# Performance work log

Measured on AMD Instinct MI355X. Metric: run time of the kernel, lower is better.

The kernel has to match this reference:

```python
import math
import jax, jax.numpy as jnp
from jax import lax
import numpy as np

D_MODEL = 1024
BATCH = 2
SEQ = 8192
DEPTH = 1

SSD_EXPAND = 2
D_INNER = SSD_EXPAND * D_MODEL
SSD_HEAD_DIM = 64
SSD_HEADS = D_INNER // SSD_HEAD_DIM
SSD_GROUPS = 4
D_STATE = 128
CONV_WIDTH = 4
SSD_CHUNK = 128
D_XBC = D_INNER + 2 * SSD_GROUPS * D_STATE
DIFF_HEADS = 8
DIFF_HEAD_DIM = 64
DIFF_V_DIM = 2 * DIFF_HEAD_DIM
DIFF_QK = DIFF_HEADS * 2 * DIFF_HEAD_DIM
DIFF_V = DIFF_HEADS * DIFF_V_DIM
Q_BLOCK = 128
MEM_LEN = 256
MEM_HEADS = 4
MEM_HEAD_DIM = D_MODEL // MEM_HEADS
PEER_HEADS = 8
PEER_N_KEYS = 128
PEER_N_EXPERTS = PEER_N_KEYS * PEER_N_KEYS
PEER_D_KEY = 256
PEER_HALF = PEER_D_KEY // 2
PEER_TOPK = 16
PEER_BLOCK = 128
ALPHA = (2 * DEPTH) ** 0.25
BETA = (8 * DEPTH) ** -0.25
LN_EPS = 1e-5
RMS_EPS = 1e-5
D_IN_PROJ = D_INNER + D_XBC + SSD_HEADS + 2 * DIFF_QK + DIFF_V + 2 * D_MODEL


def _split_cols(h):
    sizes = (D_INNER, D_XBC, SSD_HEADS, DIFF_QK, DIFF_QK, DIFF_V, D_MODEL, D_MODEL)
    offs = np.cumsum(sizes)[:-1].tolist()
    return jnp.split(h, offs, axis=-1)


def layer_norm(x, g, b):
    xf = x.astype(jnp.float32)
    mu = jnp.mean(xf, axis=-1, keepdims=True)
    var = jnp.mean(jnp.square(xf - mu), axis=-1, keepdims=True)
    return ((xf - mu) * lax.rsqrt(var + LN_EPS) * g + b).astype(x.dtype)


def rms_norm(x, w):
    xf = x.astype(jnp.float32)
    xf = xf * lax.rsqrt(jnp.mean(jnp.square(xf), axis=-1, keepdims=True) + RMS_EPS)
    return (xf * w).astype(x.dtype)


def causal_dwconv(x, w, b):
    y = lax.conv_general_dilated(
        x, w[:, None, :], window_strides=(1,), padding=[(CONV_WIDTH - 1, 0)],
        dimension_numbers=("NWC", "WIO", "NWC"), feature_group_count=x.shape[-1])
    return y + b


def ssd_chunked(X, dtA, Bm, Cm):
    b, l, h, p = X.shape
    g, n = Bm.shape[2], Bm.shape[3]
    e = h // g
    c = l // SSD_CHUNK
    L = SSD_CHUNK
    X = X.reshape(b, c, L, g, e, p)
    A = dtA.astype(jnp.float32).reshape(b, c, L, g, e)
    Bm = Bm.reshape(b, c, L, g, n)
    Cm = Cm.reshape(b, c, L, g, n)
    Acs = jnp.cumsum(A, axis=2)
    AcsT = jnp.moveaxis(Acs, 2, -1)
    seg = AcsT[..., :, None] - AcsT[..., None, :]
    tril = jnp.tril(jnp.ones((L, L), dtype=bool))
    decay = jnp.exp(jnp.where(tril, seg, -jnp.inf))
    CB = jnp.einsum("bclgn,bcsgn->bcgls", Cm, Bm)
    M = CB[:, :, :, None] * decay
    y_diag = jnp.einsum("bcgels,bcsgep->bclgep", M, X)
    decay_states = jnp.exp(Acs[:, :, -1:] - Acs)
    states = jnp.einsum("bclgn,bclgep->bcgepn", Bm, X * decay_states[..., None])
    chunk_decay = jnp.exp(Acs[:, :, -1])

    def step(h_prev, inp):
        st, dec = inp
        return h_prev * dec[..., None, None] + st, h_prev

    h0 = jnp.zeros_like(states[:, 0])
    _, prev = lax.scan(step, h0, (jnp.moveaxis(states, 1, 0), jnp.moveaxis(chunk_decay, 1, 0)))
    prev = jnp.moveaxis(prev, 0, 1)
    y_off = jnp.einsum("bclgn,bcgepn->bclgep", Cm, prev) * jnp.exp(Acs)[..., None]
    return (y_diag + y_off).reshape(b, l, h, p)


def mamba2_branch(z, xbc, dt_raw, conv_w, conv_b, dt_bias, a_log, d_skip, norm_w):
    bsz, seq, _ = z.shape
    xbc = jax.nn.silu(causal_dwconv(xbc, conv_w, conv_b))
    xs, bm, cm = jnp.split(xbc, [D_INNER, D_INNER + SSD_GROUPS * D_STATE], axis=-1)
    dt = jax.nn.softplus(dt_raw.astype(jnp.float32) + dt_bias.astype(jnp.float32))
    a = -jnp.exp(a_log.astype(jnp.float32))
    xh = xs.reshape(bsz, seq, SSD_HEADS, SSD_HEAD_DIM)
    y = ssd_chunked(xh * dt[..., None], dt * a,
                    bm.reshape(bsz, seq, SSD_GROUPS, D_STATE),
                    cm.reshape(bsz, seq, SSD_GROUPS, D_STATE))
    y = y + d_skip[:, None] * xh
    y = y.reshape(bsz, seq, D_INNER) * jax.nn.silu(z)
    yg = y.astype(jnp.float32).reshape(bsz, seq, SSD_GROUPS, D_INNER // SSD_GROUPS)
    yg = yg * lax.rsqrt(jnp.mean(jnp.square(yg), axis=-1, keepdims=True) + RMS_EPS)
    return (yg.reshape(bsz, seq, D_INNER) * norm_w).astype(z.dtype)


def diff_attention(q, k, v, lam, lambda_init, subln_w):
    bsz, seq, _ = q.shape
    nb = seq // Q_BLOCK
    qb = q.reshape(bsz, nb, Q_BLOCK, DIFF_HEADS, 2, DIFF_HEAD_DIM).transpose(1, 0, 3, 4, 2, 5)
    qb = qb * (DIFF_HEAD_DIM ** -0.5)
    kt = k.reshape(bsz, seq, DIFF_HEADS, 2, DIFF_HEAD_DIM).transpose(0, 2, 3, 1, 4)
    vt = v.reshape(bsz, seq, DIFF_HEADS, DIFF_V_DIM).transpose(0, 2, 1, 3)
    key_pos = jnp.arange(seq)

    def one_block(args):
        qblk, blk = args
        s = jnp.einsum("bhmqd,bhmkd->bhmqk", qblk, kt).astype(jnp.float32)
        q_pos = blk * Q_BLOCK + jnp.arange(Q_BLOCK)
        s = jnp.where(key_pos[None, :] <= q_pos[:, None], s, -jnp.inf)
        p = jax.nn.softmax(s, axis=-1)
        att = p[:, :, 0] - lam * p[:, :, 1]
        return jnp.einsum("bhqk,bhkv->bhqv", att.astype(vt.dtype), vt)

    o = lax.map(one_block, (qb, jnp.arange(nb)))
    o = o.transpose(1, 0, 3, 2, 4).reshape(bsz, seq, DIFF_HEADS, DIFF_V_DIM)
    o = rms_norm(o, subln_w) * (1.0 - lambda_init)
    return o.reshape(bsz, seq, DIFF_V)


def memory_cross_attention(x, mem, wq, wk, wv, wo):
    bsz, seq, _ = x.shape
    m = mem.shape[1]
    q = (x @ wq).reshape(bsz, seq, MEM_HEADS, MEM_HEAD_DIM)
    k = (mem @ wk).reshape(bsz, m, MEM_HEADS, MEM_HEAD_DIM)
    v = (mem @ wv).reshape(bsz, m, MEM_HEADS, MEM_HEAD_DIM)
    s = jnp.einsum("bshd,bmhd->bhsm", q, k).astype(jnp.float32) * (MEM_HEAD_DIM ** -0.5)
    p = jax.nn.softmax(s, axis=-1).astype(x.dtype)
    o = jnp.einsum("bhsm,bmhd->bshd", p, v).reshape(bsz, seq, D_MODEL)
    return o @ wo


def peer_ffn(x, wq, sub_keys, peer_u, peer_v):
    bsz, seq, _ = x.shape
    q = (x @ wq).reshape(bsz, seq, PEER_HEADS, 2, PEER_HALF)
    s = jnp.einsum("bshtd,htkd->bshtk", q, sub_keys).astype(jnp.float32)
    top_s, top_i = lax.top_k(s, PEER_TOPK)
    cand_s = (top_s[..., 0, :, None] + top_s[..., 1, None, :]).reshape(bsz, seq, PEER_HEADS, PEER_TOPK * PEER_TOPK)
    cand_i = (top_i[..., 0, :, None] * PEER_N_KEYS + top_i[..., 1, None, :]).reshape(bsz, seq, PEER_HEADS, PEER_TOPK * PEER_TOPK)
    best_s, best_j = lax.top_k(cand_s, PEER_TOPK)
    idx = jnp.take_along_axis(cand_i, best_j, axis=-1)
    gate = jax.nn.softmax(best_s, axis=-1).astype(x.dtype)
    nb = seq // PEER_BLOCK

    def blockify(t):
        return t.reshape(bsz, nb, PEER_BLOCK, *t.shape[2:]).swapaxes(0, 1)

    def one_block(args):
        xb, ib, gb = args
        u = jnp.take(peer_u, ib, axis=0)
        hid = jnp.einsum("bqhkd,bqd->bqhk", u, xb)
        w = gb * jax.nn.gelu(hid, approximate=False)
        vv = jnp.take(peer_v, ib, axis=0)
        return jnp.einsum("bqhk,bqhkd->bqd", w, vv)

    y = lax.map(one_block, (blockify(x), blockify(idx), blockify(gate)))
    return y.swapaxes(0, 1).reshape(bsz, seq, D_MODEL)


def setup_inputs(seed: int = 0) -> dict:
    key = jax.random.key(seed)
    ks = iter(jax.random.split(key, 40))

    def nrm(shape, std):
        return jax.random.normal(next(ks), shape, jnp.float32) * std

    def near_one(shape):
        return 1.0 + 0.01 * jax.random.normal(next(ks), shape, jnp.float32)

    dt0 = jnp.exp(jax.random.uniform(next(ks), (DEPTH, SSD_HEADS), jnp.float32,
                                     math.log(1e-3), math.log(1e-1)))
    dt_bias = dt0 + jnp.log(-jnp.expm1(-dt0))
    a_log = jnp.log(jax.random.uniform(next(ks), (DEPTH, SSD_HEADS), jnp.float32, 1.0, 16.0))
    return {
        "x": nrm((BATCH, SEQ, D_MODEL), 1.0),
        "mem": nrm((BATCH, MEM_LEN, D_MODEL), 1.0),
        "w_in": nrm((DEPTH, D_MODEL, D_IN_PROJ), D_MODEL ** -0.5),
        "conv_w": nrm((DEPTH, CONV_WIDTH, D_XBC), CONV_WIDTH ** -0.5),
        "conv_b": nrm((DEPTH, D_XBC), 0.01),
        "dt_bias": dt_bias,
        "a_log": a_log,
        "d_skip": near_one((DEPTH, SSD_HEADS)),
        "ssd_norm_w": near_one((DEPTH, D_INNER)),
        "w_ssd_br": nrm((DEPTH, D_INNER, D_MODEL), D_INNER ** -0.5),
        "lam_q": nrm((DEPTH, 2, DIFF_HEAD_DIM), 0.1),
        "lam_k": nrm((DEPTH, 2, DIFF_HEAD_DIM), 0.1),
        "subln_w": near_one((DEPTH, DIFF_V_DIM)),
        "w_diff_br": nrm((DEPTH, DIFF_V, D_MODEL), DIFF_V ** -0.5),
        "gate_bias": nrm((DEPTH, 2, D_MODEL), 0.01),
        "w_o": nrm((DEPTH, D_MODEL, D_MODEL), BETA * D_MODEL ** -0.5),
        "ln1_g": near_one((DEPTH, D_MODEL)),
        "ln1_b": nrm((DEPTH, D_MODEL), 0.01),
        "w_cq": nrm((DEPTH, D_MODEL, D_MODEL), D_MODEL ** -0.5),
        "w_ck": nrm((DEPTH, D_MODEL, D_MODEL), D_MODEL ** -0.5),
        "w_cv": nrm((DEPTH, D_MODEL, D_MODEL), D_MODEL ** -0.5),
        "w_co": nrm((DEPTH, D_MODEL, D_MODEL), BETA * D_MODEL ** -0.5),
        "ln2_g": near_one((DEPTH, D_MODEL)),
        "ln2_b": nrm((DEPTH, D_MODEL), 0.01),
        "w_pq": nrm((DEPTH, D_MODEL, PEER_HEADS * PEER_D_KEY), D_MODEL ** -0.5),
        "sub_keys": nrm((DEPTH, PEER_HEADS, 2, PEER_N_KEYS, PEER_HALF), PEER_HALF ** -0.5),
        "peer_u": nrm((DEPTH, PEER_N_EXPERTS, D_MODEL), D_MODEL ** -0.5),
        "peer_v": nrm((DEPTH, PEER_N_EXPERTS, D_MODEL), BETA * PEER_HEADS ** -0.5),
        "ln3_g": near_one((DEPTH, D_MODEL)),
# ... rest of the reference not shown
```

## Files before the change

### kernel.hip

```cpp
#include <hip/hip_runtime.h>
#include <hip/hip_cooperative_groups.h>
namespace cg = cooperative_groups;
#include <cstdio>
#include <cstdint>
#include <cmath>
#include <type_traits>

typedef unsigned short bf16_t;
typedef float f32x4 __attribute__((ext_vector_type(4)));
typedef unsigned u32x4 __attribute__((ext_vector_type(4)));
typedef unsigned u32x2 __attribute__((ext_vector_type(2)));

constexpr int D = 1024, BATCH = 2, SEQ = 8192, M = BATCH * SEQ;
constexpr int DI = 2048, NH = 32, HP = 64, NG = 4, DS = 128, DXBC = 3072;
constexpr int AH = 8, AD = 64, AV = 128;
constexpr int MEML = 256, MH = 4, MHD = 256;
constexpr int PH = 8, PK = 128, PDK = 256, PHALF = 128, PTOP = 16;
constexpr int NIN = 10272, NINP = 10240;
constexpr float ALPHA = 1.189207115002721f;
constexpr float LOG2E = 1.4426950408889634f;
constexpr float QSCALE = 0.125f * LOG2E;
constexpr float CQSCALE = 0.0625f * LOG2E;
constexpr float LAMBDA_INIT = 0.2f;
constexpr int HC_Z = 0, HC_XBC = 2048, HC_Q = 5120, HC_K = 6144, HC_V = 7168, HC_GS = 8192, HC_GA = 9216, HP_ = NINP;

constexpr size_t MiB = 1u << 20;
constexpr size_t WS_CTL = 0;
constexpr size_t WS_WIN = 1 * MiB;
constexpr size_t WS_WSSD = 21 * MiB;
constexpr size_t WS_WDIFF = 25 * MiB, WS_WO = 27 * MiB, WS_WCQ = 29 * MiB, WS_WCKV = 31 * MiB  , WS_WCO = 35 * MiB;
constexpr size_t WS_WPQ = 37 * MiB;
constexpr size_t WS_SUBK = 41 * MiB;
constexpr size_t WS_MEMB = 42 * MiB;
constexpr size_t WS_KCVC = 43 * MiB;
constexpr size_t WS_DT = 45 * MiB;
constexpr size_t WS_XB = 47 * MiB;
constexpr size_t WS_H = 79 * MiB;
constexpr size_t WS_T1 = 239 * MiB;
constexpr size_t WS_PU = 79 * MiB, WS_PV = 111 * MiB;
constexpr size_t WS_QC = 143 * MiB, WS_XO = 175 * MiB;
constexpr size_t WS_QP = 207 * MiB;
constexpr size_t WS_IDX = 143 * MiB, WS_GATE = 151 * MiB;
constexpr size_t WS_END = 271 * MiB;
constexpr int CW_LAM = 64;

__device__ __forceinline__ int opaque_tid() { int t = threadIdx.x; asm volatile("" : "+v"(t)); return t; }
__device__ __forceinline__ unsigned f2bf(float f) { unsigned u = __builtin_bit_cast(unsigned, f); return (u + 0x7fffu + ((u >> 16) & 1u)) >> 16; }
__device__ __forceinline__ float bf2f(unsigned h) { return __builtin_bit_cast(float, h << 16); }
__device__ __forceinline__ unsigned pk2(float lo, float hi) { return f2bf(lo) | (f2bf(hi) << 16); }
__device__ __forceinline__ float bflo(unsigned w) { return __builtin_bit_cast(float, w << 16); }
__device__ __forceinline__ float bfhi(unsigned w) { return __builtin_bit_cast(float, w & 0xffff0000u); }
__device__ __forceinline__ float sigmoidf_(float v) { return __builtin_amdgcn_rcpf(1.f + __expf(-v)); }
__device__ __forceinline__ float siluf_(float v) { return v * __builtin_amdgcn_rcpf(1.f + __expf(-v)); }
__device__ __forceinline__ float wave_sum(float v) {
#pragma unroll
    for (int o = 1; o < 64; o <<= 1) v += __shfl_xor(v, o);
    return v;
}
__device__ __forceinline__ float wave_max(float v) {
#pragma unroll
    for (int o = 1; o < 64; o <<= 1) v = fmaxf(v, __shfl_xor(v, o));
    return v;
}

__device__ __forceinline__ void store_bf16x8(bf16_t* p, const float (&v)[8]) { u32x4 w; w.x = pk2(v[0], v[1]); w.y = pk2(v[2], v[3]); w.z = pk2(v[4], v[5]); w.w = pk2(v[6], v[7]); *(u32x4*)p = w; }
struct EpiPlain { bf16_t* O; int ldc; float scale;
    __device__ __forceinline__ void operator()(int row, int col0, const float (&v)[8]) const { float o[8];
#pragma unroll
        for (int j = 0; j < 8; ++j) o[j] = v[j] * scale; store_bf16x8(O + (size_t)row * ldc + col0, o); } };
struct EpiInProj { bf16_t* H; const float* gate_bias;
    __device__ __forceinline__ void operator()(int row, int col0, const float (&v)[8]) const { float o[8];
        if (col0 >= HC_GS) { const float* gb = gate_bias + (col0 - HC_GS);
#pragma unroll
            for (int j = 0; j < 8; ++j) o[j] = sigmoidf_(v[j] + gb[j]); }
        else { const float s = (col0 >= HC_Q && col0 < HC_K) ? QSCALE : 1.f;
#pragma unroll
            for (int j = 0; j < 8; ++j) o[j] = v[j] * s; }
        store_bf16x8(H + (size_t)row * HP_ + col0, o); } };
struct EpiGate1 { const bf16_t* H; float* T1;
    __device__ __forceinline__ void operator()(int row, int col0, const float (&v)[8]) const {
        const u32x4 g = *(const u32x4*)(H + (size_t)row * HP_ + HC_GS + col0); const unsigned gw[4] = {g.x, g.y, g.z, g.w};
        float* t = T1 + (size_t)row * D + col0;
#pragma unroll
        for (int j = 0; j < 4; ++j) { t[2 * j] = bflo(gw[j]) * v[2 * j]; t[2 * j + 1] = bfhi(gw[j]) * v[2 * j + 1]; } } };
struct EpiGate2 { bf16_t* H; const float* T1;
    __device__ __forceinline__ void operator()(int row, int col0, const float (&v)[8]) const {
        const u32x4 g = *(const u32x4*)(H + (size_t)row * HP_ + HC_GA + col0); const unsigned gw[4] = {g.x, g.y, g.z, g.w};
        const float* t = T1 + (size_t)row * D + col0; float o[8];
#pragma unroll
        for (int j = 0; j < 4; ++j) { o[2 * j] = t[2 * j] + bflo(gw[j]) * v[2 * j]; o[2 * j + 1] = t[2 * j + 1] + bfhi(gw[j]) * v[2 * j + 1]; }
        store_bf16x8(H + (size_t)row * HP_ + HC_K + col0, o); } };
struct EpiResid { const float* base; float* out; int row_off; int pad_;
// ... 219 lines not shown
    }
#undef DA_LOAD
#undef DA_WRITE
    const float inv = 1.f / (lrow + __shfl_xor(lrow, 32));
    DA_LAS float* X = (DA_LAS float*)(lds + XOFF) + rb * 4096 + lane;
    if (mp == 1) {
#pragma unroll
        for (int i = 0; i < 4; ++i)
#pragma unroll
            for (int r = 0; r < 16; ++r) X[(i * 16 + r) * 64] = oT[i][r] * inv;
    }
    __syncthreads();
    if (mp == 0) {
        float ss = 0.f;
#pragma unroll
        for (int i = 0; i < 4; ++i)
#pragma unroll
            for (int r = 0; r < 16; ++r) { const float o = oT[i][r] * inv - lam * X[(i * 16 + r) * 64]; oT[i][r] = o; ss += o * o; }
        ss += __shfl_xor(ss, 32);
        const float rr = rsqrtf(ss * (1.f / 128.f) + 1e-5f) * (1.f - LAMBDA_INIT);
        bf16_t* op = Hb + (size_t)qrow * HP_ + HC_Q + h * 128 + 4 * hh;
#pragma unroll
        for (int i = 0; i < 4; ++i)
#pragma unroll
            for (int g = 0; g < 4; ++g) { const int d0 = 32 * i + 8 * g; const f32x4 sw = *(const f32x4*)(subln_w + d0 + 4 * hh);
                uint2 o; o.x = pk2(oT[i][4 * g] * rr * sw.x, oT[i][4 * g + 1] * rr * sw.y); o.y = pk2(oT[i][4 * g + 2] * rr * sw.z, oT[i][4 * g + 3] * rr * sw.w);
                if (STORE || o.x == 0x12345u) *(uint2*)(op + d0) = o; }
    }
    __syncthreads();
}
}
namespace ssd {
#define SS_LAS __attribute__((address_space(3)))
typedef short bf16x8 __attribute__((ext_vector_type(8)));
typedef short s16x4 __attribute__((ext_vector_type(4)));
typedef float f32x16 __attribute__((ext_vector_type(16)));
constexpr int XP = 192;
constexpr int BPT = 320;
constexpr int CP = 272;
__device__ __forceinline__ s16x4 vtr(const SS_LAS unsigned char* p) { typedef short v4i16_t __attribute__((ext_vector_type(4))); return __builtin_bit_cast(s16x4, __builtin_amdgcn_ds_read_tr16_b64_v4i16((SS_LAS v4i16_t*)p)); }
__device__ __forceinline__ unsigned cvtpk(float lo, float hi) { typedef float f2 __attribute__((ext_vector_type(2))); typedef __bf16 b2 __attribute__((ext_vector_type(2))); f2 v = {lo, hi}; b2 b = __builtin_convertvector(v, b2); return __builtin_bit_cast(unsigned, b); }
__device__ __forceinline__ void acs_tables(SS_LAS float* ACS, SS_LAS float* DTS, const float* __restrict__ DTb, const float* __restrict__ a_log, int c, int g) {
    const int tid_ = opaque_tid(); const int lane = tid_ & 63, e = __builtin_amdgcn_readfirstlane(tid_ >> 6), h = 8 * g + e;
    const float a = -expf(a_log[h]);
    const float d0 = DTb[(size_t)(128 * c + 2 * lane) * 32 + h], d1 = DTb[(size_t)(128 * c + 2 * lane + 1) * 32 + h];
    const float a0 = d0 * a, a1 = d1 * a;
    float sc = a0 + a1;
#pragma unroll
    for (int o = 1; o < 64; o <<= 1) { const float v = __shfl_up(sc, o); if (lane >= o) sc += v; }
    const float ex = sc - (a0 + a1);
    ACS[(2 * lane) * 8 + e] = ex + a0; ACS[(2 * lane + 1) * 8 + e] = ex + a0 + a1;
    DTS[(2 * lane) * 8 + e] = d0; DTS[(2 * lane + 1) * 8 + e] = d1;
}
template <class F> __device__ __forceinline__ void conv_item(const bf16_t* __restrict__ Hb, int t0, int l0, int xch0, const float* __restrict__ conv_w, const float* __restrict__ conv_b, F sink) {
    float w[4][8], bias[8];
#pragma unroll
    for (int j = 0; j < 4; ++j) { const f32x4 a = *(const f32x4*)(conv_w + j * DXBC + xch0), b = *(const f32x4*)(conv_w + j * DXBC + xch0 + 4); w[j][0] = a.x; w[j][1] = a.y; w[j][2] = a.z; w[j][3] = a.w; w[j][4] = b.x; w[j][5] = b.y; w[j][6] = b.z; w[j][7] = b.w; }
    { const f32x4 a = *(const f32x4*)(conv_b + xch0), b = *(const f32x4*)(conv_b + xch0 + 4); bias[0] = a.x; bias[1] = a.y; bias[2] = a.z; bias[3] = a.w; bias[4] = b.x; bias[5] = b.y; bias[6] = b.z; bias[7] = b.w; }
    const bf16_t* src = Hb + HC_XBC + xch0;
    u32x4 rw[11];
#pragma unroll
    for (int i = 0; i < 11; ++i) { const int tt = t0 + l0 - 3 + i; rw[i] = *(const u32x4*)(src + (size_t)(tt < 0 ? 0 : tt) * HP_); }
    if (t0 + l0 < 3) {
#pragma unroll
        for (int i = 0; i < 3; ++i) if (t0 + l0 - 3 + i < 0) rw[i] = (u32x4){0u, 0u, 0u, 0u};
    }
#define SS_UNP(dst, q_) do { dst[0] = bflo(q_.x); dst[1] = bfhi(q_.x); dst[2] = bflo(q_.y); dst[3] = bfhi(q_.y); dst[4] = bflo(q_.z); dst[5] = bfhi(q_.z); dst[6] = bflo(q_.w); dst[7] = bfhi(q_.w); } while (0)
    float x0[8], x1[8], x2[8];
    SS_UNP(x0, rw[0]); SS_UNP(x1, rw[1]); SS_UNP(x2, rw[2]);
#pragma unroll
    for (int i = 0; i < 8; ++i) {
        float x3[8]; SS_UNP(x3, rw[3 + i]);
        float v[8];
#pragma unroll
        for (int k = 0; k < 8; ++k) { const float a = bias[k] + w[0][k] * x0[k] + w[1][k] * x1[k] + w[2][k] * x2[k] + w[3][k] * x3[k]; v[k] = a * __builtin_amdgcn_rcpf(1.f + __expf(-a)); x0[k] = x1[k]; x1[k] = x2[k]; x2[k] = x3[k]; }
        sink(l0 + i, v);
    }
#undef SS_UNP
}
constexpr int A_BS = 0, A_XD = 128 * BPT  , A_ACS = A_XD + 2 * 128 * XP  , A_DTS = A_ACS + 4096, A_END = A_DTS + 4096;
__device__ __forceinline__ void phaseA_unit(SS_LAS unsigned char* lds, const bf16_t* __restrict__ Hb, const float* __restrict__ DTb, const float* __restrict__ conv_w, const float* __restrict__ conv_b,
                                            const float* __restrict__ a_log, bf16_t* __restrict__ ST, float* __restrict__ CD, int c, int g) {
    const int tid = opaque_tid(), lane = tid & 63, w = __builtin_amdgcn_readfirstlane(tid >> 6), c32 = lane & 31, hh = lane >> 5;
    SS_LAS float* ACS = (SS_LAS float*)(lds + A_ACS); SS_LAS float* DTS = (SS_LAS float*)(lds + A_DTS);
    acs_tables(ACS, DTS, DTb, a_log, c, g);
    __syncthreads();
    if (tid < 8) CD[c * 32 + 8 * g + tid] = __expf(ACS[127 * 8 + tid]);
    auto stageX = [&](int e, int item, int buf) {
        const int cg = item >> 4, seg = item & 15; const float aend = ACS[127 * 8 + e];
        conv_item(Hb, 128 * c, 8 * seg, g * 512 + e * 64 + cg * 8, conv_w, conv_b, [&](int l, const float (&v)[8]) {
            const float sc = DTS[l * 8 + e] * __expf(aend - ACS[l * 8 + e]);
            u32x4 o; o.x = cvtpk(v[0] * sc, v[1] * sc); o.y = cvtpk(v[2] * sc, v[3] * sc); o.z = cvtpk(v[4] * sc, v[5] * sc); o.w = cvtpk(v[6] * sc, v[7] * sc);
            *(SS_LAS u32x4*)(lds + A_XD + buf * 128 * XP + l * XP + cg * 16) = o; });
    };
    if (tid < 256) { const int cg = tid >> 4, seg = tid & 15;
        conv_item(Hb, 128 * c, 8 * seg, 2048 + g * 128 + cg * 8, conv_w, conv_b, [&](int l, const float (&v)[8]) {
            u32x4 o; o.x = cvtpk(v[0], v[1]); o.y = cvtpk(v[2], v[3]); o.z = cvtpk(v[4], v[5]); o.w = cvtpk(v[6], v[7]);
            *(SS_LAS u32x4*)(lds + A_BS + l * BPT + cg * 16) = o; });
    } else if (tid < 384) stageX(0, tid - 256, 0);
    __syncthreads();
    const int pb = w & 1, nb = w >> 1;
    const int rsel = ((lane & 15) >> 2), csel = 16 * ((lane >> 4) & 1) + 4 * (lane & 3);
    for (int e = 0; e < 8; ++e) {
        if (e + 1 < 8 && tid >= 384) stageX(e + 1, tid - 384, (e + 1) & 1);
        f32x16 acc = (f32x16){0.f, 0.f, 0.f, 0.f, 0.f, 0.f, 0.f, 0.f, 0.f, 0.f, 0.f, 0.f, 0.f, 0.f, 0.f, 0.f};
        const SS_LAS unsigned char* bp = lds + A_BS + (8 * hh + rsel) * BPT + (32 * nb + csel) * 2;
        const SS_LAS unsigned char* xp = lds + A_XD + (e & 1) * 128 * XP + (8 * hh + rsel) * XP + (32 * pb + csel) * 2;
#pragma unroll
        for (int ks = 0; ks < 8; ++ks) {
            const s16x4 b0 = vtr(bp + (16 * ks) * BPT), b1 = vtr(bp + (16 * ks + 4) * BPT), x0 = vtr(xp + (16 * ks) * XP), x1 = vtr(xp + (16 * ks + 4) * XP);
            const bf16x8 bf = (bf16x8){b0[0], b0[1], b0[2], b0[3], b1[0], b1[1], b1[2], b1[3]}, xf = (bf16x8){x0[0], x0[1], x0[2], x0[3], x1[0], x1[1], x1[2], x1[3]};
            acc = __builtin_amdgcn_mfma_f32_32x32x16_bf16(bf, xf, acc, 0, 0, 0);
        }
        bf16_t* sp = ST + ((size_t)(c * 32 + 8 * g + e) * 64 + 32 * pb + c32) * 128 + 32 * nb + 4 * hh;
#pragma unroll
        for (int q = 0; q < 4; ++q) { uint2 o; o.x = cvtpk(acc[4 * q], acc[4 * q + 1]); o.y = cvtpk(acc[4 * q + 2], acc[4 * q + 3]); *(uint2*)(sp + 8 * q) = o; }
        __syncthreads();
    }
}
__device__ __forceinline__ void scan_phase(bf16_t* __restrict__ ST, const float* __restrict__ CD, int gtid) {
    const int h = gtid >> 12;
    unsigned* p = (unsigned*)ST + gtid;
    float r0 = 0.f, r1 = 0.f;
    for (int c0 = 0; c0 < 64; c0 += 16) {
        unsigned v[16]; float d[16];
#pragma unroll
        for (int i = 0; i < 16; ++i) { v[i] = p[(size_t)(c0 + i) * 131072]; d[i] = CD[(c0 + i) * 32 + h]; }
#pragma unroll
        for (int i = 0; i < 16; ++i) { p[(size_t)(c0 + i) * 131072] = cvtpk(r0, r1); r0 = r0 * d[i] + bflo(v[i]); r1 = r1 * d[i] + bfhi(v[i]); }
    }
}
constexpr int C_CS = 0, C_BS = 128 * CP  , C_X1 = C_BS  , C_CBT = 2 * 128 * CP  , C_X0 = C_CBT + 32768  , C_ACS = C_X0 + 128 * XP  , C_DTS = C_ACS + 4096,
              C_SSQ = C_DTS + 4096, C_END = C_SSQ + 1024;
static_assert(C_END <= 147456 && 128 * XP <= 128 * CP, "ssd phase C LDS");
template <bool STORE = true> __device__ __forceinline__ void phaseC_unit(SS_LAS unsigned char* lds, bf16_t* __restrict__ Hb, const float* __restrict__ DTb, const float* __restrict__ conv_w, const float* __restrict__ conv_b,
                                            const float* __restrict__ a_log, const float* __restrict__ d_skip, const float* __restrict__ norm_w, const bf16_t* __restrict__ ST, int c, int g) {
    const int tid = opaque_tid(), lane = tid & 63, w = __builtin_amdgcn_readfirstlane(tid >> 6), c32 = lane & 31, hh = lane >> 5;
    SS_LAS float* ACS = (SS_LAS float*)(lds + C_ACS); SS_LAS float* DTS = (SS_LAS float*)(lds + C_DTS); SS_LAS float* SSQ = (SS_LAS float*)(lds + C_SSQ);
    acs_tables(ACS, DTS, DTb, a_log, c, g);
    auto stageX = [&](int e, int item, int buf) {
        const int cg = item >> 4, seg = item & 15;
        conv_item(Hb, 128 * c, 8 * seg, g * 512 + e * 64 + cg * 8, conv_w, conv_b, [&](int l, const float (&v)[8]) {
            u32x4 o; o.x = cvtpk(v[0], v[1]); o.y = cvtpk(v[2], v[3]); o.z = cvtpk(v[4], v[5]); o.w = cvtpk(v[6], v[7]);
            *(SS_LAS u32x4*)(lds + (buf ? C_X1 : C_X0) + l * XP + cg * 16) = o; });
    };
    { const int isC = tid >> 8, it = tid & 255, cg = it >> 4, seg = it & 15;
        conv_item(Hb, 128 * c, 8 * seg, 2048 + isC * 512 + g * 128 + cg * 8, conv_w, conv_b, [&](int l, const float (&v)[8]) {
            u32x4 o; o.x = cvtpk(v[0], v[1]); o.y = cvtpk(v[2], v[3]); o.z = cvtpk(v[4], v[5]); o.w = cvtpk(v[6], v[7]);
            *(SS_LAS u32x4*)(lds + (isC ? C_CS : C_BS) + l * CP + cg * 16) = o; }); }
    if (tid < 128) stageX(0, tid, 0);
    __syncthreads();
    for (int i = w; i < 10; i += 8) {
        const int sb = (i < 4) ? 0 : (i < 7) ? 1 : (i < 9) ? 2 : 3, lb = (i < 4) ? i : (i < 7) ? i - 3 : (i < 9) ? i - 5 : 3;
        f32x16 acc = (f32x16){0.f, 0.f, 0.f, 0.f, 0.f, 0.f, 0.f, 0.f, 0.f, 0.f, 0.f, 0.f, 0.f, 0.f, 0.f, 0.f};
        const SS_LAS unsigned char* bp = lds + C_BS + (32 * sb + c32) * CP + 16 * hh, *cp = lds + C_CS + (32 * lb + c32) * CP + 16 * hh;
#pragma unroll
        for (int ks = 0; ks < 8; ++ks) acc = __builtin_amdgcn_mfma_f32_32x32x16_bf16(*(const SS_LAS bf16x8*)(bp + 32 * ks), *(const SS_LAS bf16x8*)(cp + 32 * ks), acc, 0, 0, 0);
        SS_LAS unsigned* o = (SS_LAS unsigned*)(lds + C_CBT) + (sb * 4 + lb) * 512 + lane;
#pragma unroll
        for (int q = 0; q < 8; ++q) o[q * 64] = cvtpk(acc[2 * q], acc[2 * q + 1]);
    }
    __syncthreads();
    const int pb = w & 1, lb = w >> 1, lrow = 32 * lb + c32;
    const int rsel = ((lane & 15) >> 2), csel = 16 * ((lane >> 4) & 1) + 4 * (lane & 3);
    unsigned ypk[8][8];
    float ssq = 0.f;
    for (int e = 0; e < 8; ++e) {
        const int h = 8 * g + e;
        if (e + 1 < 8 && tid >= 384) stageX(e + 1, tid - 384, (e + 1) & 1);
        const int xoff = (e & 1) ? C_X1 : C_X0;
        f32x16 acc = (f32x16){0.f, 0.f, 0.f, 0.f, 0.f, 0.f, 0.f, 0.f, 0.f, 0.f, 0.f, 0.f, 0.f, 0.f, 0.f, 0.f};
        {
            const bf16_t* pp = ST + ((size_t)(c * 32 + h) * 64 + 32 * pb + c32) * 128 + 8 * hh;
            const SS_LAS unsigned char* cp = lds + C_CS + lrow * CP + 16 * hh;
#pragma unroll
            for (int ks = 0; ks < 8; ++ks) acc = __builtin_amdgcn_mfma_f32_32x32x16_bf16(*(const bf16x8*)(pp + 16 * ks), *(const SS_LAS bf16x8*)(cp + 32 * ks), acc, 0, 0, 0);
        }
        const float al = ACS[lrow * 8 + e], eal = __expf(al);
#pragma unroll
        for (int r = 0; r < 16; ++r) acc[r] *= eal;
        for (int sb = 0; sb <= lb; ++sb) {
            const SS_LAS unsigned* cbp = (const SS_LAS unsigned*)(lds + C_CBT) + (sb * 4 + lb) * 512 + lane;
            float m[16];
#pragma unroll
            for (int q = 0; q < 8; ++q) { const unsigned u = cbp[q * 64]; m[2 * q] = bflo(u); m[2 * q + 1] = bfhi(u); }
#pragma unroll
            for (int r = 0; r < 16; ++r) { const int srow = 32 * sb + (r & 3) + 8 * (r >> 2) + 4 * hh;
                const float f = __expf(al - ACS[srow * 8 + e]) * DTS[srow * 8 + e];
                m[r] = (srow <= lrow) ? m[r] * f : 0.f; }
            const SS_LAS unsigned char* xp = lds + xoff + (32 * sb + 4 * hh + rsel) * XP + (32 * pb + csel) * 2;
#pragma unroll
            for (int ks = 0; ks < 2; ++ks) {
                const s16x4 x0 = vtr(xp + (16 * ks) * XP), x1 = vtr(xp + (16 * ks + 8) * XP);
                const bf16x8 xf = (bf16x8){x0[0], x0[1], x0[2], x0[3], x1[0], x1[1], x1[2], x1[3]};
                u32x4 mm; mm.x = cvtpk(m[8 * ks], m[8 * ks + 1]); mm.y = cvtpk(m[8 * ks + 2], m[8 * ks + 3]); mm.z = cvtpk(m[8 * ks + 4], m[8 * ks + 5]); mm.w = cvtpk(m[8 * ks + 6], m[8 * ks + 7]);
                acc = __builtin_amdgcn_mfma_f32_32x32x16_bf16(xf, __builtin_bit_cast(bf16x8, mm), acc, 0, 0, 0);
            }
        }
        const float dsk = d_skip[h];
        const bf16_t* zp = Hb + (size_t)(128 * c + lrow) * HP_ + HC_Z + g * 512 + e * 64 + 32 * pb + 4 * hh;
        const SS_LAS unsigned char* xr = lds + xoff + lrow * XP + (32 * pb + 4 * hh) * 2;
        unsigned yt[8];
#pragma unroll
        for (int q = 0; q < 4; ++q) {
            const u32x2 zz = *(const u32x2*)(zp + 8 * q); const u32x2 xx = *(const SS_LAS u32x2*)(xr + 16 * q);
            const float zv[4] = {bflo(zz.x), bfhi(zz.x), bflo(zz.y), bfhi(zz.y)}, xv[4] = {bflo(xx.x), bfhi(xx.x), bflo(xx.y), bfhi(xx.y)};
            float y[4];
#pragma unroll
            for (int k = 0; k < 4; ++k) { y[k] = (acc[4 * q + k] + dsk * xv[k]) * (zv[k] * __builtin_amdgcn_rcpf(1.f + __expf(-zv[k]))); ssq += y[k] * y[k]; }
            yt[2 * q] = cvtpk(y[0], y[1]); yt[2 * q + 1] = cvtpk(y[2], y[3]);
        }
#define SS_YSET(E) case E: { _Pragma("unroll") for (int q_ = 0; q_ < 8; ++q_) ypk[E][q_] = yt[q_]; } break;
        switch (e) { SS_YSET(0) SS_YSET(1) SS_YSET(2) SS_YSET(3) SS_YSET(4) SS_YSET(5) SS_YSET(6) default: { _Pragma("unroll") for (int q_ = 0; q_ < 8; ++q_) ypk[7][q_] = yt[q_]; } break; }
#undef SS_YSET
        __syncthreads();
    }
    ssq += __shfl_xor(ssq, 32);
    if (hh == 0) SSQ[pb * 128 + lrow] = ssq;
    __syncthreads();
    const float rstd = rsqrtf((SSQ[lrow] + SSQ[128 + lrow]) * (1.f / 512.f) + 1e-5f);
    bf16_t* op = Hb + (size_t)(128 * c + lrow) * HP_ + HC_Z + g * 512 + 32 * pb + 4 * hh;
    const float* nw = norm_w + g * 512 + 32 * pb + 4 * hh;
// ... 489 lines not shown
            else if (it < I4) sp::transpose_item(PIN(15), D, 0, D, 32, (bf16_t*)(ws + WS_WO), 0, scr, it - I3, lane);
            else if (it < I5) sp::transpose_item(PIN(18), D, 0, D, 32, (bf16_t*)(ws + WS_WCQ), 0, scr, it - I4, lane);
            else if (it < I6) sp::transpose_item(PIN(19), D, 0, D, 32, WckvT, 0, scr, it - I5, lane);
            else if (it < I7) sp::transpose_item(PIN(20), D, 0, D, 32, WckvT, 1024, scr, it - I6, lane);
            else if (it < I8) sp::transpose_item(PIN(21), D, 0, D, 32, (bf16_t*)(ws + WS_WCO), 0, scr, it - I7, lane);
            else sp::transpose_item(PIN(24), 2048, 0, D, 64, (bf16_t*)(ws + WS_WPQ), 0, scr, it - I8, lane);
        }
        const float* x = PIN(0);
        sp::cvt_range(x, (bf16_t*)(ws + WS_XB), (size_t)M * D / 4, gtid, gthreads);
        sp::cvt_range(PIN(1), (bf16_t*)(ws + WS_MEMB), (size_t)BATCH * MEML * D / 4, gtid, gthreads);
        sp::cvt_range(PIN(25), (bf16_t*)(ws + WS_SUBK), (size_t)PH * 2 * PK * PHALF / 4, gtid, gthreads);
        __syncthreads();
        sp::dt_stage_w((SP_LAS float*)lds, w_in);
        for (int it = c; it < M / 4; it += G) sp::dt_item((SP_LAS float*)lds, (SP_LAS float*)lds + 32768, (SP_LAS float*)lds + 36896  , x, PIN(5), (float*)(ws + WS_DT), it);
        __syncthreads();
        if (c == 0 && tid == 0) { const float* lam_q = PIN(10); const float* lam_k = PIN(11); float s0 = 0.f, s1 = 0.f;
            for (int i = 0; i < 64; ++i) { s0 += lam_q[i] * lam_k[i]; s1 += lam_q[64 + i] * lam_k[64 + i]; }
            ((float*)(ws + WS_CTL))[CW_LAM] = expf(s0) - expf(s1) + LAMBDA_INIT; }
    }
    GSYNC();
    { PH_BEGIN; unsigned char* ws = PWS;
      run_gemm(lds, (const bf16_t*)(ws + WS_MEMB), D, (const bf16_t*)(ws + WS_WCKV), BATCH * MEML, D, D, EpiPlain{(bf16_t*)(ws + WS_KCVC), D, 1.f});
      for (int bb = 0; bb < BATCH; ++bb)
          run_gemm(lds, (const bf16_t*)(ws + WS_WCKV) + (size_t)D * D, D, (const bf16_t*)(ws + WS_MEMB) + (size_t)bb * MEML * D, D, MEML, D, EpiPlain{(bf16_t*)(ws + WS_KCVC) + (size_t)BATCH * MEML * D + (size_t)bb * D * MEML, MEML, 1.f});
      run_gemm(lds, (const bf16_t*)(ws + WS_XB), D, (const bf16_t*)(ws + WS_WIN), SEQ, NINP, D, EpiInProj{(bf16_t*)(ws + WS_H), PIN(14)}); }
    GSYNC();
#pragma unroll 1
    for (int b = 0; b < BATCH; ++b) {
        { PH_BEGIN; unsigned char* ws = PWS; const int c = blockIdx.x, G = gridDim.x;
          bf16_t* H = (bf16_t*)(ws + WS_H); const float* DTb = (const float*)(ws + WS_DT) + (size_t)b * SEQ * 32;
          for (int u = c; u < 256; u += G) ssd::phaseA_unit((SS_LAS unsigned char*)lds, H, DTb, PIN(3), PIN(4), PIN(6), (bf16_t*)(ws + WS_T1), (float*)(ws + WS_CTL) + 1024, u >> 2, u & 3);
          const float lam = ((const float*)(ws + WS_CTL))[CW_LAM]; const float* subln_w = PIN(12);
#if PROBE_ATTN
          for (int u = c; u < 256; u += G) { const int h = u >> 5, j = u & 31;
              dattn::unit<false>((DA_LAS unsigned char*)lds, H, h, 63 - j, subln_w, lam);
              dattn::unit<false>((DA_LAS unsigned char*)lds, H, h, j, subln_w, lam); }
#endif
          for (int u = c; u < 256; u += G) { const int h = u >> 5, j = u & 31;
              dattn::unit((DA_LAS unsigned char*)lds, H, h, 63 - j, subln_w, lam);
              dattn::unit((DA_LAS unsigned char*)lds, H, h, j, subln_w, lam); } }
        GSYNC();
        { PH_BEGIN; unsigned char* ws = PWS; const int tid = opaque_tid();
          for (size_t i = (size_t)blockIdx.x * 512 + tid; i < 131072; i += (size_t)gridDim.x * 512) ssd::scan_phase((bf16_t*)(ws + WS_T1), (const float*)(ws + WS_CTL) + 1024, (int)i); }
        GSYNC();
        { PH_BEGIN; unsigned char* ws = PWS; const int c = blockIdx.x, G = gridDim.x;
#if PROBE_SSD
          for (int u = c; u < 256; u += G) ssd::phaseA_unit((SS_LAS unsigned char*)lds, (bf16_t*)(ws + WS_H), (const float*)(ws + WS_DT) + (size_t)b * SEQ * 32, PIN(3), PIN(4), PIN(6), (bf16_t*)(POUT + (size_t)SEQ * D), (float*)(ws + WS_CTL) + 8192, u >> 2, u & 3);
          for (int u = c; u < 256; u += G) ssd::phaseC_unit<false>((SS_LAS unsigned char*)lds, (bf16_t*)(ws + WS_H), (const float*)(ws + WS_DT) + (size_t)b * SEQ * 32, PIN(3), PIN(4), PIN(6), PIN(7), PIN(8), (const bf16_t*)(ws + WS_T1), u >> 2, u & 3);
#endif
          for (int u = c; u < 256; u += G) ssd::phaseC_unit((SS_LAS unsigned char*)lds, (bf16_t*)(ws + WS_H), (const float*)(ws + WS_DT) + (size_t)b * SEQ * 32, PIN(3), PIN(4), PIN(6), PIN(7), PIN(8), (const bf16_t*)(ws + WS_T1), u >> 2, u & 3); }
        GSYNC();
        { PH_BEGIN; unsigned char* ws = PWS; bf16_t* H = (bf16_t*)(ws + WS_H); float* T1 = (float*)(ws + WS_T1);
          run_gemm(lds, H + HC_Z, HP_, (const bf16_t*)(ws + WS_WSSD), SEQ, D, DI, EpiGate1{H, T1});
          run_gemm(lds, H + HC_Q, HP_, (const bf16_t*)(ws + WS_WDIFF), SEQ, D, D, EpiGate2{H, T1}); }
        GSYNC();
        { PH_BEGIN; unsigned char* ws = PWS;
          run_gemm(lds, (const bf16_t*)(ws + WS_H) + HC_K, HP_, (const bf16_t*)(ws + WS_WO), SEQ, D, D, EpiResid{PIN(0), POUT, b * SEQ, 0}); }
        GSYNC();
        if (b + 1 < BATCH) {
            { PH_BEGIN; unsigned char* ws = PWS;
              run_gemm(lds, (const bf16_t*)(ws + WS_XB) + (size_t)(b + 1) * SEQ * D, D, (const bf16_t*)(ws + WS_WIN), SEQ, NINP, D, EpiInProj{(bf16_t*)(ws + WS_H), PIN(14)}); }
            GSYNC();
        }
    }
    { PH_BEGIN; unsigned char* ws = PWS; const int tid = opaque_tid(), lane = tid & 63, wave = __builtin_amdgcn_readfirstlane(tid >> 6), c = blockIdx.x, G = gridDim.x;
      const size_t gtid = (size_t)c * 512 + tid, gthreads = (size_t)G * 512;
      float* out = POUT; const float* g = PIN(16); const float* bb = PIN(17); bf16_t* XB = (bf16_t*)(ws + WS_XB);
      for (int r = c * 8 + wave; r < M; r += G * 8) sp::ln_row(out, g, bb, XB, r, lane);
      sp::cvt_fp8_range(PIN(26), ws + WS_PU, (size_t)PK * PK * D / 16, sp::PEER_SU, gtid, gthreads);
      sp::cvt_fp8_range(PIN(27), ws + WS_PV, (size_t)PK * PK * D / 16, sp::PEER_SV, gtid, gthreads); }
    GSYNC();
    { PH_BEGIN; unsigned char* ws = PWS;
      run_gemm(lds, (const bf16_t*)(ws + WS_XB), D, (const bf16_t*)(ws + WS_WCQ), M, D, D, EpiPlain{(bf16_t*)(ws + WS_QC), D, CQSCALE}); }
    GSYNC();
    { PH_BEGIN; unsigned char* ws = PWS; const int c = blockIdx.x, G = gridDim.x;
      for (int u = c; u < 256; u += G) xattn::unit((XA_LAS unsigned char*)lds, (const bf16_t*)(ws + WS_QC), (const bf16_t*)(ws + WS_KCVC), (const bf16_t*)(ws + WS_KCVC) + (size_t)BATCH * MEML * D, (bf16_t*)(ws + WS_XO), u >> 2, u & 3); }
    GSYNC();
    { PH_BEGIN; unsigned char* ws = PWS; float* out = POUT;
      run_gemm(lds, (const bf16_t*)(ws + WS_XO), D, (const bf16_t*)(ws + WS_WCO), M, D, D, EpiResid{out, out, 0, 0}); }
    GSYNC();
    { PH_BEGIN; unsigned char* ws = PWS; const int tid = opaque_tid(), lane = tid & 63, wave = __builtin_amdgcn_readfirstlane(tid >> 6), c = blockIdx.x, G = gridDim.x;
      float* out = POUT; const float* g = PIN(22); const float* bb = PIN(23); bf16_t* XB = (bf16_t*)(ws + WS_XB);
      for (int r = c * 8 + wave; r < M; r += G * 8) sp::ln_row(out, g, bb, XB, r, lane); }
    GSYNC();
    { PH_BEGIN; unsigned char* ws = PWS;
      run_gemm(lds, (const bf16_t*)(ws + WS_XB), D, (const bf16_t*)(ws + WS_WPQ), M, 2048, D, EpiPlain{(bf16_t*)(ws + WS_QP), 2048, 1.f}); }
    GSYNC();
    { PH_BEGIN; unsigned char* ws = PWS; const int c = blockIdx.x, G = gridDim.x;
      for (int t = 64 * c; t < M; t += 64 * G)
          for (int hp = 0; hp < 4; ++hp) psel::step((PS_LAS int*)lds, (const bf16_t*)(ws + WS_QP), (const bf16_t*)(ws + WS_SUBK), (int*)(ws + WS_IDX), (float*)(ws + WS_GATE), t, hp); }
    GSYNC();
    { PH_BEGIN; unsigned char* ws = PWS; const int tid = opaque_tid(), lane = tid & 63, wave = __builtin_amdgcn_readfirstlane(tid >> 6);
      float* out = POUT; const float* g3 = PIN(28); const float* b3 = PIN(29);
      for (int t = blockIdx.x * 8 + wave; t < M; t += gridDim.x * 8) sp::gather_wave(out, out, ws + WS_PU, ws + WS_PV, (const int*)(ws + WS_IDX), (const float*)(ws + WS_GATE), g3, b3, t, lane); }
}

extern "C" void kernel_launch(void* const* d_in, const int* in_sizes, int n_in, void* d_out, int out_size, void* d_ws, size_t ws_size, hipStream_t stream) {
    static int grid_blocks = 0;
    if (grid_blocks == 0) {
        if (n_in != 30 || out_size != M * D || ws_size < WS_END) { fprintf(stderr, "kernel_launch: unexpected sizes n_in %d out %d ws %zu (need %zu)\n", n_in, out_size, ws_size, (size_t)WS_END); grid_blocks = -1; return; }
        int dev = 0, cus = 0, per_cu = 0;
        (void)hipGetDevice(&dev); (void)hipDeviceGetAttribute(&cus, hipDeviceAttributeMultiprocessorCount, dev);
        (void)hipFuncSetAttribute((const void*)hybrid_fwd, hipFuncAttributeMaxDynamicSharedMemorySize, LDS_BYTES);
        if (hipOccupancyMaxActiveBlocksPerMultiprocessor(&per_cu, (const void*)hybrid_fwd, 512, LDS_BYTES) != hipSuccess || per_cu < 1) { fprintf(stderr, "kernel_launch: occupancy query failed (%d)\n", per_cu); per_cu = 1; }
        (void)hipGetLastError();
        grid_blocks = cus * 1;
    }
    if (grid_blocks < 0) return;
    if (hipMemsetAsync(d_ws, 0, 65536, stream) != hipSuccess) { fprintf(stderr, "kernel_launch: memset of control words failed\n"); return; }
    Params p{};
    for (int i = 0; i < 30; ++i) p.in[i] = (const float*)d_in[i];
    p.out = (float*)d_out; p.ws = (unsigned char*)d_ws;
    void* args[] = {&p};
    hipError_t e = hipLaunchCooperativeKernel((const void*)hybrid_fwd, dim3(grid_blocks), dim3(512), args, LDS_BYTES, stream);
    if (e != hipSuccess) fprintf(stderr, "cooperative launch failed: %s (grid %d)\n", hipGetErrorString(e), grid_blocks);
}
```

Measured before the change: 2.609 ms.

## Overlap PEER fp8 weight conversion with gate GEMM phase and rebalance conv staging

Moves the fp8 conversion of the PEER expert tables out of the post-trunk layernorm phase and into the last batch's gate-GEMM phase, run by the upper half of the blocks. The workspace is relaid so the converted tables live in the now-free XB region and the layernorm output gets its own buffer. The SSD conv staging is also reworked to give each thread 4 timesteps instead of 8, so all 512 threads share conv and staging work. The aim is to hide the conversion behind GEMM work and even out per-thread load. The risk is that the half-grid conversion slows the GEMM phase, or that the new buffer aliasing conflicts with live data.

```diff
diff --git a/kernel.hip b/kernel.hip
--- a/kernel.hip
+++ b/kernel.hip
@@ -37,7 +37,8 @@
 constexpr size_t WS_XB = 47 * MiB;
 constexpr size_t WS_H = 79 * MiB;
 constexpr size_t WS_T1 = 239 * MiB;
-constexpr size_t WS_PU = 79 * MiB, WS_PV = 111 * MiB;
+constexpr size_t WS_PU = 47 * MiB, WS_PV = 63 * MiB;
+constexpr size_t WS_X1B = 79 * MiB;
 constexpr size_t WS_QC = 143 * MiB, WS_XO = 175 * MiB;
 constexpr size_t WS_QP = 207 * MiB;
 constexpr size_t WS_IDX = 143 * MiB, WS_GATE = 151 * MiB;
@@ -363,15 +364,15 @@
     ACS[(2 * lane) * 8 + e] = ex + a0; ACS[(2 * lane + 1) * 8 + e] = ex + a0 + a1;
     DTS[(2 * lane) * 8 + e] = d0; DTS[(2 * lane + 1) * 8 + e] = d1;
 }
-template <class F> __device__ __forceinline__ void conv_item(const bf16_t* __restrict__ Hb, int t0, int l0, int xch0, const float* __restrict__ conv_w, const float* __restrict__ conv_b, F sink) {
+template <int NT, class F> __device__ __forceinline__ void conv_item(const bf16_t* __restrict__ Hb, int t0, int l0, int xch0, const float* __restrict__ conv_w, const float* __restrict__ conv_b, F sink) {
     float w[4][8], bias[8];
 #pragma unroll
     for (int j = 0; j < 4; ++j) { const f32x4 a = *(const f32x4*)(conv_w + j * DXBC + xch0), b = *(const f32x4*)(conv_w + j * DXBC + xch0 + 4); w[j][0] = a.x; w[j][1] = a.y; w[j][2] = a.z; w[j][3] = a.w; w[j][4] = b.x; w[j][5] = b.y; w[j][6] = b.z; w[j][7] = b.w; }
     { const f32x4 a = *(const f32x4*)(conv_b + xch0), b = *(const f32x4*)(conv_b + xch0 + 4); bias[0] = a.x; bias[1] = a.y; bias[2] = a.z; bias[3] = a.w; bias[4] = b.x; bias[5] = b.y; bias[6] = b.z; bias[7] = b.w; }
     const bf16_t* src = Hb + HC_XBC + xch0;
-    u32x4 rw[11];
-#pragma unroll
-    for (int i = 0; i < 11; ++i) { const int tt = t0 + l0 - 3 + i; rw[i] = *(const u32x4*)(src + (size_t)(tt < 0 ? 0 : tt) * HP_); }
+    u32x4 rw[NT + 3];
+#pragma unroll
+    for (int i = 0; i < NT + 3; ++i) { const int tt = t0 + l0 - 3 + i; rw[i] = *(const u32x4*)(src + (size_t)(tt < 0 ? 0 : tt) * HP_); }
     if (t0 + l0 < 3) {
 #pragma unroll
         for (int i = 0; i < 3; ++i) if (t0 + l0 - 3 + i < 0) rw[i] = (u32x4){0u, 0u, 0u, 0u};
@@ -380,7 +381,7 @@
     float x0[8], x1[8], x2[8];
     SS_UNP(x0, rw[0]); SS_UNP(x1, rw[1]); SS_UNP(x2, rw[2]);
 #pragma unroll
-    for (int i = 0; i < 8; ++i) {
+    for (int i = 0; i < NT; ++i) {
         float x3[8]; SS_UNP(x3, rw[3 + i]);
         float v[8];
 #pragma unroll
@@ -398,22 +399,22 @@
     __syncthreads();
     if (tid < 8) CD[c * 32 + 8 * g + tid] = __expf(ACS[127 * 8 + tid]);
     auto stageX = [&](int e, int item, int buf) {
-        const int cg = item >> 4, seg = item & 15; const float aend = ACS[127 * 8 + e];
-        conv_item(Hb, 128 * c, 8 * seg, g * 512 + e * 64 + cg * 8, conv_w, conv_b, [&](int l, const float (&v)[8]) {
+        const int cg = item >> 5, seg = item & 31; const float aend = ACS[127 * 8 + e];
+        conv_item<4>(Hb, 128 * c, 4 * seg, g * 512 + e * 64 + cg * 8, conv_w, conv_b, [&](int l, const float (&v)[8]) {
             const float sc = DTS[l * 8 + e] * __expf(aend - ACS[l * 8 + e]);
             u32x4 o; o.x = cvtpk(v[0] * sc, v[1] * sc); o.y = cvtpk(v[2] * sc, v[3] * sc); o.z = cvtpk(v[4] * sc, v[5] * sc); o.w = cvtpk(v[6] * sc, v[7] * sc);
             *(SS_LAS u32x4*)(lds + A_XD + buf * 128 * XP + l * XP + cg * 16) = o; });
     };
-    if (tid < 256) { const int cg = tid >> 4, seg = tid & 15;
-        conv_item(Hb, 128 * c, 8 * seg, 2048 + g * 128 + cg * 8, conv_w, conv_b, [&](int l, const float (&v)[8]) {
+    { const int cg = tid >> 5, seg = tid & 31;
+        conv_item<4>(Hb, 128 * c, 4 * seg, 2048 + g * 128 + cg * 8, conv_w, conv_b, [&](int l, const float (&v)[8]) {
             u32x4 o; o.x = cvtpk(v[0], v[1]); o.y = cvtpk(v[2], v[3]); o.z = cvtpk(v[4], v[5]); o.w = cvtpk(v[6], v[7]);
-            *(SS_LAS u32x4*)(lds + A_BS + l * BPT + cg * 16) = o; });
-    } else if (tid < 384) stageX(0, tid - 256, 0);
+            *(SS_LAS u32x4*)(lds + A_BS + l * BPT + cg * 16) = o; }); }
+    if (tid < 256) stageX(0, tid, 0);
     __syncthreads();
     const int pb = w & 1, nb = w >> 1;
     const int rsel = ((lane & 15) >> 2), csel = 16 * ((lane >> 4) & 1) + 4 * (lane & 3);
     for (int e = 0; e < 8; ++e) {
-        if (e + 1 < 8 && tid >= 384) stageX(e + 1, tid - 384, (e + 1) & 1);
+        if (e + 1 < 8 && tid >= 256) stageX(e + 1, tid - 256, (e + 1) & 1);
         f32x16 acc = (f32x16){0.f, 0.f, 0.f, 0.f, 0.f, 0.f, 0.f, 0.f, 0.f, 0.f, 0.f, 0.f, 0.f, 0.f, 0.f, 0.f};
         const SS_LAS unsigned char* bp = lds + A_BS + (8 * hh + rsel) * BPT + (32 * nb + csel) * 2;
         const SS_LAS unsigned char* xp = lds + A_XD + (e & 1) * 128 * XP + (8 * hh + rsel) * XP + (32 * pb + csel) * 2;
@@ -450,16 +451,16 @@
     SS_LAS float* ACS = (SS_LAS float*)(lds + C_ACS); SS_LAS float* DTS = (SS_LAS float*)(lds + C_DTS); SS_LAS float* SSQ = (SS_LAS float*)(lds + C_SSQ);
     acs_tables(ACS, DTS, DTb, a_log, c, g);
     auto stageX = [&](int e, int item, int buf) {
-        const int cg = item >> 4, seg = item & 15;
-        conv_item(Hb, 128 * c, 8 * seg, g * 512 + e * 64 + cg * 8, conv_w, conv_b, [&](int l, const float (&v)[8]) {
+        const int cg = item >> 5, seg = item & 31;
+        conv_item<4>(Hb, 128 * c, 4 * seg, g * 512 + e * 64 + cg * 8, conv_w, conv_b, [&](int l, const float (&v)[8]) {
             u32x4 o; o.x = cvtpk(v[0], v[1]); o.y = cvtpk(v[2], v[3]); o.z = cvtpk(v[4], v[5]); o.w = cvtpk(v[6], v[7]);
             *(SS_LAS u32x4*)(lds + (buf ? C_X1 : C_X0) + l * XP + cg * 16) = o; });
     };
     { const int isC = tid >> 8, it = tid & 255, cg = it >> 4, seg = it & 15;
-        conv_item(Hb, 128 * c, 8 * seg, 2048 + isC * 512 + g * 128 + cg * 8, conv_w, conv_b, [&](int l, const float (&v)[8]) {
+        conv_item<8>(Hb, 128 * c, 8 * seg, 2048 + isC * 512 + g * 128 + cg * 8, conv_w, conv_b, [&](int l, const float (&v)[8]) {
             u32x4 o; o.x = cvtpk(v[0], v[1]); o.y = cvtpk(v[2], v[3]); o.z = cvtpk(v[4], v[5]); o.w = cvtpk(v[6], v[7]);
             *(SS_LAS u32x4*)(lds + (isC ? C_CS : C_BS) + l * CP + cg * 16) = o; }); }
-    if (tid < 128) stageX(0, tid, 0);
+    if (tid < 256) stageX(0, tid, 0);
     __syncthreads();
     for (int i = w; i < 10; i += 8) {
         const int sb = (i < 4) ? 0 : (i < 7) ? 1 : (i < 9) ? 2 : 3, lb = (i < 4) ? i : (i < 7) ? i - 3 : (i < 9) ? i - 5 : 3;
@@ -478,7 +479,7 @@
     float ssq = 0.f;
     for (int e = 0; e < 8; ++e) {
         const int h = 8 * g + e;
-        if (e + 1 < 8 && tid >= 384) stageX(e + 1, tid - 384, (e + 1) & 1);
+        if (e + 1 < 8 && tid >= 256) stageX(e + 1, tid - 256, (e + 1) & 1);
         const int xoff = (e & 1) ? C_X1 : C_X0;
         f32x16 acc = (f32x16){0.f, 0.f, 0.f, 0.f, 0.f, 0.f, 0.f, 0.f, 0.f, 0.f, 0.f, 0.f, 0.f, 0.f, 0.f, 0.f};
         {
@@ -1074,7 +1075,11 @@
         GSYNC();
         { PH_BEGIN; unsigned char* ws = PWS; bf16_t* H = (bf16_t*)(ws + WS_H); float* T1 = (float*)(ws + WS_T1);
           run_gemm(lds, H + HC_Z, HP_, (const bf16_t*)(ws + WS_WSSD), SEQ, D, DI, EpiGate1{H, T1});
-          run_gemm(lds, H + HC_Q, HP_, (const bf16_t*)(ws + WS_WDIFF), SEQ, D, D, EpiGate2{H, T1}); }
+          run_gemm(lds, H + HC_Q, HP_, (const bf16_t*)(ws + WS_WDIFF), SEQ, D, D, EpiGate2{H, T1});
+          if (b == BATCH - 1 && 2 * (int)blockIdx.x >= (int)gridDim.x) { const int tid = opaque_tid(); const int half = (gridDim.x + 1) / 2;
+              const size_t gt = (size_t)(blockIdx.x - half) * 512 + tid, gn = (size_t)(gridDim.x - half) * 512;
+              sp::cvt_fp8_range(PIN(26), ws + WS_PU, (size_t)PK * PK * D / 16, sp::PEER_SU, gt, gn);
+              sp::cvt_fp8_range(PIN(27), ws + WS_PV, (size_t)PK * PK * D / 16, sp::PEER_SV, gt, gn); } }
         GSYNC();
         { PH_BEGIN; unsigned char* ws = PWS;
           run_gemm(lds, (const bf16_t*)(ws + WS_H) + HC_K, HP_, (const bf16_t*)(ws + WS_WO), SEQ, D, D, EpiResid{PIN(0), POUT, b * SEQ, 0}); }
@@ -1086,14 +1091,11 @@
         }
     }
     { PH_BEGIN; unsigned char* ws = PWS; const int tid = opaque_tid(), lane = tid & 63, wave = __builtin_amdgcn_readfirstlane(tid >> 6), c = blockIdx.x, G = gridDim.x;
-      const size_t gtid = (size_t)c * 512 + tid, gthreads = (size_t)G * 512;
-      float* out = POUT; const float* g = PIN(16); const float* bb = PIN(17); bf16_t* XB = (bf16_t*)(ws + WS_XB);
-      for (int r = c * 8 + wave; r < M; r += G * 8) sp::ln_row(out, g, bb, XB, r, lane);
-      sp::cvt_fp8_range(PIN(26), ws + WS_PU, (size_t)PK * PK * D / 16, sp::PEER_SU, gtid, gthreads);
-      sp::cvt_fp8_range(PIN(27), ws + WS_PV, (size_t)PK * PK * D / 16, sp::PEER_SV, gtid, gthreads); }
+      float* out = POUT; const float* g = PIN(16); const float* bb = PIN(17); bf16_t* XB = (bf16_t*)(ws + WS_X1B);
+      for (int r = c * 8 + wave; r < M; r += G * 8) sp::ln_row(out, g, bb, XB, r, lane); }
     GSYNC();
     { PH_BEGIN; unsigned char* ws = PWS;
-      run_gemm(lds, (const bf16_t*)(ws + WS_XB), D, (const bf16_t*)(ws + WS_WCQ), M, D, D, EpiPlain{(bf16_t*)(ws + WS_QC), D, CQSCALE}); }
+      run_gemm(lds, (const bf16_t*)(ws + WS_X1B), D, (const bf16_t*)(ws + WS_WCQ), M, D, D, EpiPlain{(bf16_t*)(ws + WS_QC), D, CQSCALE}); }
     GSYNC();
     { PH_BEGIN; unsigned char* ws = PWS; const int c = blockIdx.x, G = gridDim.x;
       for (int u = c; u < 256; u += G) xattn::unit((XA_LAS unsigned char*)lds, (const bf16_t*)(ws + WS_QC), (const bf16_t*)(ws + WS_KCVC), (const bf16_t*)(ws + WS_KCVC) + (size_t)BATCH * MEML * D, (bf16_t*)(ws + WS_XO), u >> 2, u & 3); }
@@ -1102,11 +1104,11 @@
       run_gemm(lds, (const bf16_t*)(ws + WS_XO), D, (const bf16_t*)(ws + WS_WCO), M, D, D, EpiResid{out, out, 0, 0}); }
     GSYNC();
     { PH_BEGIN; unsigned char* ws = PWS; const int tid = opaque_tid(), lane = tid & 63, wave = __builtin_amdgcn_readfirstlane(tid >> 6), c = blockIdx.x, G = gridDim.x;
-      float* out = POUT; const float* g = PIN(22); const float* bb = PIN(23); bf16_t* XB = (bf16_t*)(ws + WS_XB);
+      float* out = POUT; const float* g = PIN(22); const float* bb = PIN(23); bf16_t* XB = (bf16_t*)(ws + WS_X1B);
       for (int r = c * 8 + wave; r < M; r += G * 8) sp::ln_row(out, g, bb, XB, r, lane); }
     GSYNC();
     { PH_BEGIN; unsigned char* ws = PWS;
-      run_gemm(lds, (const bf16_t*)(ws + WS_XB), D, (const bf16_t*)(ws + WS_WPQ), M, 2048, D, EpiPlain{(bf16_t*)(ws + WS_QP), 2048, 1.f}); }
+      run_gemm(lds, (const bf16_t*)(ws + WS_X1B), D, (const bf16_t*)(ws + WS_WPQ), M, 2048, D, EpiPlain{(bf16_t*)(ws + WS_QP), 2048, 1.f}); }
     GSYNC();
     { PH_BEGIN; unsigned char* ws = PWS; const int c = blockIdx.x, G = gridDim.x;
       for (int t = 64 * c; t < M; t += 64 * G)
```

New measurement: 2.587 ms. About the same (-0.8%).
